# Performance work log

Measured on AMD Instinct MI355X. Metric: run time of the kernel, lower is better.

## Reference

```python
import math
import jax
import jax.numpy as jnp
from jax import lax
import numpy as np

D_MODEL = 1024
BATCH = 8
SEQ = 2048
DEPTH = 2

GRID_W = 64
CTX_LEN = 256
EPS = 1e-6
ROPE_BASE = 10000.0
N_MOD = 9
N_MOD_CTX_LAST = 5
N_BRANCH = 4
BRANCH_W = 512
FFN_HIDDEN = 2816

MLA_HEADS = 4
MLA_NOPE = 128
MLA_ROPE = 64
MLA_V = 128
MLA_Q_RANK = 256
MLA_KV_RANK = 256
MLA_BLOCK = 128
HY_W = 512
HY_EMB = 33
HY_FILT = 64
HY_SHORT = 3
HY_FAST_PCT = 0.3
HY_SLOW_PCT = 1.5
HY_TARGET = 1e-2
S5_W = 512
S5_H = 16
S5_G = S5_W // S5_H
S5_P = 64
NA_HEADS = 8
NA_DIM = 64
NA_WIN_R = 8
NA_WIN_C = 16

IN_SPLITS = (MLA_KV_RANK, MLA_ROPE, NA_HEADS * NA_DIM, NA_HEADS * NA_DIM, S5_W,
             MLA_Q_RANK, NA_HEADS * NA_DIM, 3 * HY_W, N_BRANCH * D_MODEL)
N_KV_SIDE = 5
N_IN = sum(IN_SPLITS)
N_CTX_COLS = sum(IN_SPLITS[:N_KV_SIDE])


def rms_norm(x, g):
    xf = x.astype(jnp.float32)
    y = xf * lax.rsqrt(jnp.mean(xf * xf, axis=-1, keepdims=True) + EPS)
    return (y * g.astype(jnp.float32)).astype(x.dtype)


def split_cols(z, sizes):
    return jnp.split(z, np.cumsum(sizes)[:-1].tolist(), axis=-1)


def modulated_norm(x, g, shift, scale):
    return rms_norm(x, g) * (1 + scale) + shift


def swiglu(h, w_in, w_out):
    a, b = jnp.split(h @ w_in, 2, axis=-1)
    return (jax.nn.silu(a) * b) @ w_out


def ffn_sublayer(x, mods, base, g_pre, g_post, w_in, w_out):
    h = modulated_norm(x, g_pre, mods[base], mods[base + 1])
    return x + 0.5 * mods[base + 2] * rms_norm(swiglu(h, w_in, w_out), g_post)


def axial_rope(x):
    n_tok, r = x.shape[1], x.shape[-1]
    q = r // 4
    t = jnp.arange(n_tok)
    pos = jnp.stack([t // GRID_W, t % GRID_W], axis=-1).astype(jnp.float32)
    inv = ROPE_BASE ** (-jnp.arange(q, dtype=jnp.float32) / q)
    ang = pos[:, :, None] * inv
    cos, sin = jnp.cos(ang)[:, None], jnp.sin(ang)[:, None]
    xr = x.astype(jnp.float32).reshape(x.shape[:-1] + (2, 2, q))
    x1, x2 = xr[..., 0, :], xr[..., 1, :]
    out = jnp.stack([x1 * cos - x2 * sin, x2 * cos + x1 * sin], axis=-2)
    return out.reshape(x.shape).astype(x.dtype)


def attend(q, k, v, scale):
    s = jnp.einsum('bqhe,bkhe->bhqk', q, k, preferred_element_type=jnp.float32) * scale
    p = jax.nn.softmax(s, axis=-1).astype(v.dtype)
    return jnp.einsum('bhqk,bkhe->bqhe', p, v)


def blocked_attention(q, k, v, scale):
    b, n_tok, h, e = q.shape
    nb = n_tok // MLA_BLOCK
    qb = q.reshape(b, nb, MLA_BLOCK, h, e).transpose(1, 0, 2, 3, 4)
    ob = lax.map(lambda qq: attend(qq, k, v, scale), qb)
    return ob.transpose(1, 0, 2, 3, 4).reshape(b, n_tok, h * v.shape[-1])


def mla_q(c_q, g_q, w_uq, rope):
    q = jnp.einsum('blr,rhe->blhe', rms_norm(c_q, g_q), w_uq)
    if not rope:
        return q
    return jnp.concatenate([q[..., :MLA_NOPE], axial_rope(q[..., MLA_NOPE:])], axis=-1)


def mla_kv(c_kv, k_rope, g_kv, w_ukv, rope):
    kv = jnp.einsum('blr,rhe->blhe', rms_norm(c_kv, g_kv), w_ukv)
    kr = k_rope[:, :, None, :]
    if rope:
        kr = axial_rope(kr)
    kr = jnp.broadcast_to(kr, kv.shape[:3] + (MLA_ROPE,))
    return jnp.concatenate([kv[..., :MLA_NOPE], kr], axis=-1), kv[..., MLA_NOPE:]


def neighbourhood_attention(q, k, v, k_c, v_c, rpb):
    b, n_tok, h, e = q.shape
    rows = n_tok // GRID_W
    kr = min(NA_WIN_R, rows)
    r = jnp.arange(rows)
    row_idx = jnp.clip(r - kr // 2, 0, rows - kr)[:, None] + jnp.arange(kr)
    col = jnp.arange(GRID_W)
    c0 = jnp.clip(col - NA_WIN_C // 2, 0, GRID_W - NA_WIN_C)
    in_win = (col[None, :] >= c0[:, None]) & (col[None, :] < c0[:, None] + NA_WIN_C)
    dr = row_idx - r[:, None] + NA_WIN_R - 1
    dc = jnp.clip(col[None, :] - col[:, None] + NA_WIN_C - 1, 0, 2 * NA_WIN_C - 2)
    bias = rpb[:, dr[:, None, :, None], dc[None, :, None, :]].astype(jnp.float32)
    bias = jnp.where(in_win[None, None, :, None, :], bias, -jnp.inf).reshape(h, rows, GRID_W, kr * GRID_W)
    qg = q.reshape(b, rows, GRID_W, h, e)
    kg = k.reshape(b, rows, GRID_W, h, e)[:, row_idx].reshape(b, rows, kr * GRID_W, h, e)
    vg = v.reshape(b, rows, GRID_W, h, e)[:, row_idx].reshape(b, rows, kr * GRID_W, h, e)
    scale = e ** -0.5
    s_ctx = jnp.einsum('brqhe,bkhe->bhrqk', qg, k_c, preferred_element_type=jnp.float32) * scale
    s_loc = jnp.einsum('brqhe,brkhe->bhrqk', qg, kg, preferred_element_type=jnp.float32) * scale + bias
    p = jax.nn.softmax(jnp.concatenate([s_ctx, s_loc], axis=-1), axis=-1).astype(v.dtype)
    n_c = k_c.shape[1]
    o = (jnp.einsum('bhrqk,bkhe->brqhe', p[..., :n_c], v_c)
         + jnp.einsum('bhrqk,brkhe->brqhe', p[..., n_c:], vg))
    return o.reshape(b, n_tok, h * e)


def hyena_filters(n_tok, w1, b1, f1, w2, b2, f2, w3):
    bands = (HY_EMB - 1) // 2
    t = jnp.arange(n_tok, dtype=jnp.float32)
    t01 = jnp.linspace(0.0, 1.0, n_tok, dtype=jnp.float32)[:, None]
    ang = (2.0 * math.pi * t / n_tok)[:, None] * jnp.linspace(1e-4, bands - 1, bands, dtype=jnp.float32)
    z = jnp.concatenate([t01, jnp.cos(ang), -jnp.sin(ang)], axis=-1)
    hf = jnp.sin(f1 * (z @ w1 + b1))
    hf = jnp.sin(f2 * (hf @ w2 + b2))
    hf = (hf @ w3).astype(jnp.float32)
    max_decay = math.log(HY_TARGET) / HY_FAST_PCT
    min_decay = math.log(HY_TARGET) / HY_SLOW_PCT
    deltas = jnp.abs(jnp.linspace(min_decay, max_decay, HY_W, dtype=jnp.float32))
    decay = jnp.exp(-t01 * deltas)
    return hf * jnp.concatenate([decay, decay], axis=-1)


def hyena_stream(z, conv_w, conv_b, bias_d, filt):
    b, n_tok, ch = z.shape
    pad = HY_SHORT // 2
    u = lax.conv_general_dilated(z, conv_w[:, None, :], (1,), [(pad, HY_SHORT - 1 - pad)],
                                 dimension_numbers=('NWC', 'WIO', 'NWC'), feature_group_count=ch) + conv_b
    v, x1, x0 = jnp.split(u, 3, axis=-1)
    s = (v * x1).astype(jnp.float32)
    n_fft = 2 * n_tok
    spec_h = (jnp.fft.rfft(filt[:, :HY_W], n=n_fft, axis=0)
              + jnp.conj(jnp.fft.rfft(filt[:, HY_W:], n=n_fft, axis=0)))
    y = jnp.fft.irfft(jnp.fft.rfft(s, n=n_fft, axis=1) * spec_h, n=n_fft, axis=1)[:, :n_tok]
    y = y + s * bias_d.astype(jnp.float32)
    return (x0.astype(jnp.float32) * y).astype(z.dtype)


def s5_discretize(lam_re, lam_im, log_dt, b_re, b_im):
    lam = lax.complex(jnp.minimum(lam_re.astype(jnp.float32), -1e-4), lam_im.astype(jnp.float32))
    lam_dt = lam * jnp.exp(log_dt.astype(jnp.float32))[..., None]
    lam_bar = jnp.exp(lam_dt)
    b_bar = ((lam_bar - 1.0) / lam)[..., None] * lax.complex(b_re.astype(jnp.float32), b_im.astype(jnp.float32))
    return lam_dt, lam_bar, b_bar


def _lin_combine(e1, e2):
    a1, b1 = e1
    a2, b2 = e2
    return a1 * a2, a2 * b1 + b2


def s5_scan(u, lam_dt, lam_bar, b_bar, s0, reverse):
    bu = jnp.einsum('blgh,gph->blgp', u.astype(jnp.float32).astype(jnp.complex64), b_bar)
    a = jnp.broadcast_to(lam_bar, bu.shape)
    _, xs = lax.associative_scan(_lin_combine, (a, bu), reverse=reverse, axis=1)
    if s0 is not None:
        n_tok = u.shape[1]
        steps = (n_tok - jnp.arange(n_tok) if reverse else jnp.arange(n_tok) + 1).astype(jnp.float32)
        xs = xs + jnp.exp(lam_dt * steps[:, None, None])[None] * s0[:, None]
    return xs


def s5_readout(u, xf, xb, c_re, c_im, d, w_glu, b_glu):
    cm = lax.complex(c_re.astype(jnp.float32), c_im.astype(jnp.float32))
    y = jnp.real(jnp.einsum('blgp,ghp->blgh', xf, cm[0]) + jnp.einsum('blgp,ghp->blgh', xb, cm[1]))
    b, n_tok = u.shape[:2]
    y = y.reshape(b, n_tok, S5_W) + d.astype(jnp.float32) * u.reshape(b, n_tok, S5_W).astype(jnp.float32)
    g = jax.nn.gelu(y).astype(u.dtype)
    ga, gb = jnp.split(g @ w_glu + b_glu, 2, axis=-1)
    return ga * jax.nn.sigmoid(gb)


def merge_branches(branches, gate_pre, w_branch, w_out):
    b, n_tok, _ = gate_pre.shape
    g = jax.nn.sigmoid(gate_pre.reshape(b, n_tok, N_BRANCH, D_MODEL))
    proj = jnp.einsum('blnw,nwd->blnd', jnp.stack(branches, axis=2), w_branch)
    return jnp.sum(g * proj, axis=2) @ w_out


def token_mixer(hc, hl, p, ctx_out):
    b, n_lat, _ = hl.shape
    n_ctx = hc.shape[1]
    zl = split_cols(hl @ p['w_in'], IN_SPLITS)
    if ctx_out:
        zc = split_cols(hc @ p['w_in'], IN_SPLITS)
    else:
        zc = split_cols(hc @ p['w_in'][:, :N_CTX_COLS], IN_SPLITS[:N_KV_SIDE])
    ckv_l, kr_l, nk_l, nv_l, u_l, cq_l, nq_l, hy_l, gt_l = zl
    ckv_c, kr_c, nk_c, nv_c, u_c = zc[:N_KV_SIDE]
    heads = lambda t, n: t.reshape(t.shape[:2] + (n, -1))

    mla_scale = (MLA_NOPE + MLA_ROPE) ** -0.5
    k_c, v_c = mla_kv(ckv_c, kr_c, p['mla_g_kv'], p['mla_w_ukv'], False)
    k_l, v_l = mla_kv(ckv_l, kr_l, p['mla_g_kv'], p['mla_w_ukv'], True)
    q_l = mla_q(cq_l, p['mla_g_q'], p['mla_w_uq'], True)
    a_l = blocked_attention(q_l, jnp.concatenate([k_c, k_l], axis=1),
                            jnp.concatenate([v_c, v_l], axis=1), mla_scale)

    hyp = (p['hy_w1'], p['hy_b1'], p['hy_freq1'], p['hy_w2'], p['hy_b2'], p['hy_freq2'], p['hy_w3'])
    b_l = hyena_stream(hy_l, p['hy_conv_w'], p['hy_conv_b'], p['hy_bias'], hyena_filters(n_lat, *hyp))

    lam_dt, lam_bar, b_bar = s5_discretize(p['s5_lam_re'], p['s5_lam_im'], p['s5_log_dt'],
                                           p['s5_b_re'], p['s5_b_im'])
    uc = u_c.reshape(b, n_ctx, S5_G, S5_H)
# ... rest of the reference not shown
```

## Files before the change

### kernel.hip

```cpp
#define ONE_LAUNCH 1
#include <hip/hip_runtime.h>
#include <hip/hip_bf16.h>
#include <hip/hip_cooperative_groups.h>
#include <cstdio>
namespace cg = cooperative_groups;

typedef unsigned short u16;
using bf16x8 = __attribute__((ext_vector_type(8))) short;
using f32x4 = __attribute__((ext_vector_type(4))) float;
using f32x2 = __attribute__((ext_vector_type(2))) float;
using u32x4 = __attribute__((ext_vector_type(4))) unsigned int;

#define DEV __device__ __forceinline__

constexpr int D = 1024, NB = 8, SEQ = 2048, CTXL = 256;
constexpr int NL = NB * SEQ, NC = NB * CTXL, NT = NL + NC;
constexpr int FH = 2816, NIN = 8256, ZW = 4224;
constexpr int C_CKV = 0, C_KR = 256, C_NK = 320, C_NV = 832, C_U = 1344, C_CQ = 1856, C_NQ = 2112, C_HY = 2624, C_GATE = 4160;
constexpr int KEYS = 2304;
constexpr int NCH = 72;
constexpr int RKL = 4096, RKC = 512;
constexpr int RK_LAYER = 512 * RKL + 512 * RKC;
constexpr int SMEM_BYTES = 77824;
constexpr int SMEM_TOTAL = 2 * SMEM_BYTES + 16;
constexpr float EPS = 1e-6f;

constexpr size_t ws_au(size_t v) { return (v + 255) & ~(size_t)255; }
constexpr size_t OFF_BAR = 0;
constexpr size_t OFF_XC = ws_au(OFF_BAR + (size_t)3456 * 4);
constexpr size_t OFF_MODS = ws_au(OFF_XC + (size_t)NC * D * 4);
constexpr size_t OFF_S5P = ws_au(OFF_MODS + (size_t)2 * 9 * 9216 * 4);
constexpr size_t OFF_S5F = ws_au(OFF_S5P + (size_t)128 * 2304 * 4);
constexpr size_t OFF_S5PB = ws_au(OFF_S5F + (size_t)NB * 32 * 2 * NCH * 64 * 8);
constexpr size_t OFF_S5PC = ws_au(OFF_S5PB + (size_t)128 * 128 * 16 * 2);
constexpr size_t OFF_ROPE = ws_au(OFF_S5PC + (size_t)2 * 32 * 16 * 256 * 2);
constexpr size_t OFF_RK = ws_au(OFF_ROPE + (size_t)2048 * 32 * 8);
constexpr size_t OFF_H = ws_au(OFF_RK + (size_t)2 * RK_LAYER * 2);
constexpr size_t OFF_WM = ws_au(OFF_H + (size_t)NT * D * 2);
constexpr size_t OFF_R = ws_au(OFF_WM + (size_t)12582912 * 2);
constexpr size_t OFF_HID = OFF_R;
constexpr size_t OFF_Y = OFF_R + ws_au((size_t)NT * FH * 2);
constexpr size_t OFF_Z = OFF_R;
constexpr size_t OFF_Q = ws_au(OFF_Z + (size_t)NT * ZW * 2);
constexpr size_t OFF_KB = ws_au(OFF_Q + (size_t)NT * 768 * 2);
constexpr size_t OFF_VT = ws_au(OFF_KB + (size_t)NB * 4 * KEYS * 192 * 2);
constexpr size_t OFF_NVT = ws_au(OFF_VT + (size_t)NB * 4 * 128 * KEYS * 2);
constexpr size_t OFF_BRH = ws_au(OFF_NVT + (size_t)NB * 8 * 64 * KEYS * 2);
constexpr size_t OFF_ST = ws_au(OFF_BRH + (size_t)NT * 512 * 2);
constexpr size_t WS_TOTAL = ws_au(OFF_ST + (size_t)NB * 512 * KEYS * 2);

struct Params {
  const float *x, *c, *ctx, *c_ctx, *w_mod, *b_mod, *norm_g, *ffn_w_in, *ffn_w_out, *w_in, *mla_g_q, *mla_g_kv,
      *mla_w_uq, *mla_w_ukv, *na_rpb, *hy_conv_w, *hy_conv_b, *hy_bias, *hy_w1, *hy_b1, *hy_f1, *hy_w2, *hy_b2,
      *hy_f2, *hy_w3, *s5_lam_re, *s5_lam_im, *s5_log_dt, *s5_b_re, *s5_b_im, *s5_c_re, *s5_c_im, *s5_d, *s5_w_glu,
      *s5_b_glu, *w_branch, *w_out;
  float* out;
  unsigned char* ws;
  __device__ __forceinline__ unsigned* bar() const { return (unsigned*)(ws + OFF_BAR); }
  __device__ __forceinline__ float* xc() const { return (float*)(ws + OFF_XC); }
  __device__ __forceinline__ float* mods() const { return (float*)(ws + OFF_MODS); }
  __device__ __forceinline__ float* S5P() const { return (float*)(ws + OFF_S5P); }
  __device__ __forceinline__ float* S5F() const { return (float*)(ws + OFF_S5F); }
  __device__ __forceinline__ u16* S5PB() const { return (u16*)(ws + OFF_S5PB); }
  __device__ __forceinline__ u16* S5PC() const { return (u16*)(ws + OFF_S5PC); }
  __device__ __forceinline__ float2* ROPE() const { return (float2*)(ws + OFF_ROPE); }
  __device__ __forceinline__ u16* RK() const { return (u16*)(ws + OFF_RK); }
  __device__ __forceinline__ u16* H() const { return (u16*)(ws + OFF_H); }
  __device__ __forceinline__ u16* WM() const { return (u16*)(ws + OFF_WM); }
  __device__ __forceinline__ u16* HID() const { return (u16*)(ws + OFF_HID); }
  __device__ __forceinline__ float* Y() const { return (float*)(ws + OFF_Y); }
  __device__ __forceinline__ u16* Z() const { return (u16*)(ws + OFF_Z); }
  __device__ __forceinline__ u16* Q() const { return (u16*)(ws + OFF_Q); }
  __device__ __forceinline__ u16* Kb() const { return (u16*)(ws + OFF_KB); }
  __device__ __forceinline__ u16* VT() const { return (u16*)(ws + OFF_VT); }
  __device__ __forceinline__ u16* NVT() const { return (u16*)(ws + OFF_NVT); }
  __device__ __forceinline__ u16* BRH() const { return (u16*)(ws + OFF_BRH); }
  __device__ __forceinline__ u16* ST() const { return (u16*)(ws + OFF_ST); }
  __device__ __forceinline__ u16* M() const { return (u16*)(ws + OFF_KB); }
  __device__ __forceinline__ u16* WF() const { return (u16*)(ws + OFF_NVT); }
};

DEV int tidx512() { int t = threadIdx.x; asm volatile("" : "+v"(t)); return t; }
DEV int tidx() { int t = threadIdx.x & 255; asm volatile("" : "+v"(t)); return t; }
typedef __bf16 hwbf16x2 __attribute__((ext_vector_type(2)));
DEV u16 f2bf(float f) { return __builtin_bit_cast(u16, (__bf16)f); }
DEV float bf2f(u16 h) { return __uint_as_float(((unsigned)h) << 16); }
DEV unsigned pack2(float a, float b) {
  const hwbf16x2 r = __builtin_convertvector(f32x2{a, b}, hwbf16x2);
  return __builtin_bit_cast(unsigned, r);
}
DEV float bflo(unsigned u) { return __uint_as_float(u << 16); }
DEV float bfhi(unsigned u) { return __uint_as_float(u & 0xffff0000u); }
DEV float wave_sum(float v) {
#pragma unroll
  for (int o = 32; o > 0; o >>= 1) v += __shfl_xor(v, o);
  return v;
}
DEV float sigmoidf_(float x) { return __builtin_amdgcn_rcpf(1.f + __expf(-x)); }
DEV float siluf_(float x) { return x * __builtin_amdgcn_rcpf(1.f + __expf(-x)); }

template <int NI, bool HEADMAP>
DEV void gemm_core(f32x4 (&acc)[4][NI], const u16* __restrict__ A, int lda, const u16* __restrict__ Bt,
                          int ldk, int K, int baseLo, int baseHi, int stepW, u16* sm, u16*  ) {
  constexpr int BN = NI * 32, HS = BN / 4, LDK = 72;
  constexpr int NBC = BN / 32;
  constexpr int STAGE = (128 + BN) * LDK;
  const int tid = tidx(), lane = tid & 63, w = tid >> 6, wm = w >> 1, wn = w & 1, q = lane & 15, g = lane >> 4;
  const int ar = tid >> 3, akc = tid & 7;
  const u16* Ap = A + (size_t)ar * lda + akc * 8;
  auto browp = [&](int i) __attribute__((always_inline)) {
    const int bn = ar + 32 * i;
    const int bwn = bn / (BN / 2), br = bn % (BN / 2);
    const int grow = (br < HS ? baseLo : baseHi) + bwn * stepW + (br % HS);
    return Bt + (size_t)grow * ldk + akc * 8;
  };
  const u16* Bp0 = browp(0);
  const u16* Bp1 = browp(1);
  const u16* Bp2 = browp(NBC > 2 ? 2 : 0);
// ... 217 lines not shown
    b = r >> 11;
    key = 256 + (r & 2047);
  } else {
    int rr = r - NL;
    b = rr >> 8;
    key = rr & 255;
  }
}
DEV float* xrow_ptr(const Params& p, int r) { return r < NL ? p.out + (size_t)r * D : p.xc() + (size_t)(r - NL) * D; }
DEV const float* mod_ptr(const Params& p, int layer, int r) {
  int m = r < NL ? (r >> 11) : 8;
  return p.mods() + ((size_t)layer * 9 + m) * 9216;
}

DEV void mods_task(const Params& p, int task, unsigned char* smem) {
  float* sAct = (float*)smem;
  float* sRed = sAct + 9 * 1024;
  const int layer = task / 144, cb = task % 144;
  const int tid = tidx();
  __syncthreads();
  for (int i = tid; i < 9 * 1024; i += 256) {
    int r = i >> 10, k = i & 1023;
    float v = r < 8 ? p.c[r * 1024 + k] : p.c_ctx[k];
    sAct[i] = siluf_(v);
  }
  __syncthreads();
  const int col = cb * 64 + (tid & 63), kg = tid >> 6;
  const float* W = p.w_mod + (size_t)layer * 1024 * 9216 + col;
  float acc[9];
#pragma unroll
  for (int r = 0; r < 9; r++) acc[r] = 0.f;
#pragma unroll 1
  for (int k = kg * 256; k < kg * 256 + 256; k += 32) {
    float wv[32];
#pragma unroll
    for (int j = 0; j < 32; j++) wv[j] = W[(size_t)(k + j) * 9216];
#pragma unroll
    for (int j = 0; j < 32; j++)
#pragma unroll
      for (int r = 0; r < 9; r++) acc[r] += sAct[r * 1024 + k + j] * wv[j];
  }
#pragma unroll
  for (int r = 0; r < 9; r++) sRed[(kg * 9 + r) * 64 + (tid & 63)] = acc[r];
  __syncthreads();
  for (int i = tid; i < 9 * 64; i += 256) {
    int r = i >> 6, cc = i & 63;
    float s = sRed[(0 * 9 + r) * 64 + cc] + sRed[(1 * 9 + r) * 64 + cc] + sRed[(2 * 9 + r) * 64 + cc] +
              sRed[(3 * 9 + r) * 64 + cc];
    int gc = cb * 64 + cc;
    p.mods()[((size_t)layer * 9 + r) * 9216 + gc] = s + p.b_mod[layer * 9216 + gc];
  }
}

DEV void rope_task(const Params& p, int task) {
  const int idx = task * 256 + tidx();
  const int t = idx >> 5, e = idx & 31;
  const float pos = (e & 16) ? (float)(t & 63) : (float)(t >> 6);
  const float inv = expf(-(float)(e & 15) * (9.210340371976184f / 16.f));
  float sn, cs;
  sincosf(pos * inv, &sn, &cs);
  p.ROPE()[idx] = make_float2(cs, sn);
}

DEV void s5pre_task(const Params& p, int task) {
  const int idx = task * 256 + tidx();
  const int pp = idx & 63, ldg = idx >> 6;
  float re = fminf(p.s5_lam_re[idx], -1e-4f), im = p.s5_lam_im[idx];
  float dt = expf(p.s5_log_dt[ldg]);
  float er = expf(re * dt), sn, cs;
  sincosf(im * dt, &sn, &cs);
  float lbr = er * cs, lbi = er * sn;
  float e32 = expf(32.f * re * dt), sn32, cs32;
  sincosf(32.f * im * dt, &sn32, &cs32);
  float nr = lbr - 1.f, ni = lbi, den = re * re + im * im;
  float qr = (nr * re + ni * im) / den, qi = (ni * re - nr * im) / den;
  float* o = p.S5P() + (size_t)ldg * 2304 + pp;
  o[0 * 64] = lbr;
  o[1 * 64] = lbi;
  o[2 * 64] = e32 * cs32;
  o[3 * 64] = e32 * sn32;
  const float* bre = p.s5_b_re + (size_t)idx * 16;
  const float* bim = p.s5_b_im + (size_t)idx * 16;
  {
    const int lyr = ldg >> 6, dirr = (ldg >> 5) & 1, gg_ = ldg & 31;
    const float* cre = p.s5_c_re + (size_t)ldg * 16 * 64 + pp;
    const float* cim = p.s5_c_im + (size_t)ldg * 16 * 64 + pp;
    u16* tc = p.S5PC() + ((size_t)(lyr * 32 + gg_) * 16) * 256 + dirr * 128 + pp;
    for (int h = 0; h < 16; h++) {
      tc[h * 256] = f2bf(cre[h * 64]);
      tc[h * 256 + 64] = f2bf(-cim[h * 64]);
    }
  }
  u16* tb_re = p.S5PB() + ((size_t)ldg * 128 + pp) * 16;
  u16* tb_im = p.S5PB() + ((size_t)ldg * 128 + 64 + pp) * 16;
  for (int h = 0; h < 16; h++) {
    float br = bre[h], bi = bim[h];
    const float vr = qr * br - qi * bi, vi = qr * bi + qi * br;
    o[(4 + h * 2) * 64] = vr;
    o[(5 + h * 2) * 64] = vi;
    tb_re[h] = f2bf(vr);
    tb_im[h] = f2bf(vi);
  }
}

DEV void hyfilt_task(const Params& p, int task, unsigned char* smem) {
  float* sz = (float*)smem;
  float* h1 = sz + 8 * 33;
  float* h2 = h1 + 8 * 64;
  const int layer = task / 288, tb = task % 288;
  const bool isctx = tb >= 256;
  const int L = isctx ? CTXL : SEQ;
  const int t0 = (isctx ? tb - 256 : tb) * 8;
  const int tid = tidx();
  __syncthreads();
  for (int i = tid; i < 8 * 33; i += 256) {
    int tl = i / 33, e = i % 33;
// ... 39 lines not shown
      float wf = w3[e * 1024 + c], wb = w3[e * 1024 + 512 + c];
#pragma unroll
      for (int tl = 0; tl < 8; tl++) {
        float hv = h2[tl * 64 + e];
        af[tl] += hv * wf;
        ab[tl] += hv * wb;
      }
    }
    float delta = fabsf(min_decay + (max_decay - min_decay) * ((float)c / 511.f));
    u16* rk = RKb + (size_t)c * RW;
#pragma unroll
    for (int tl = 0; tl < 8; tl++) {
      int t = t0 + tl;
      float t01 = (float)t / (float)(L - 1);
      float dec = expf(-t01 * delta);
      float vf = af[tl] * dec, vb = ab[tl] * dec;
      if (t == 0) {
        rk[Dm] = f2bf(vf + vb + p.hy_bias[layer * 512 + c]);
        rk[2 * L - 1] = 0;
      } else {
        rk[Dm - t] = f2bf(vf);
        rk[Dm + t] = f2bf(vb);
      }
    }
  }
}

DEV void write_h_row(const Params& p, int r, const float (&xv)[16], int layer, int gidx, int shift_c, int scale_c) {
  const int lane = tidx() & 63;
  float ss = 0.f;
#pragma unroll
  for (int i = 0; i < 16; i++) ss += xv[i] * xv[i];
  ss = wave_sum(ss);
  const float rstd = rsqrtf(ss * (1.f / 1024.f) + EPS);
  const float* gg = p.norm_g + ((size_t)layer * 6 + gidx) * 1024;
  const float* md = mod_ptr(p, layer, r);
#pragma unroll
  for (int k = 0; k < 4; k++) {
    const int c0 = k * 256 + lane * 4;
    float4 g4 = *(const float4*)(gg + c0);
    float4 sh = *(const float4*)(md + shift_c * 1024 + c0);
    float4 sc = *(const float4*)(md + scale_c * 1024 + c0);
    float h0 = xv[k * 4 + 0] * rstd * g4.x * (1.f + sc.x) + sh.x;
    float h1 = xv[k * 4 + 1] * rstd * g4.y * (1.f + sc.y) + sh.y;
    float h2 = xv[k * 4 + 2] * rstd * g4.z * (1.f + sc.z) + sh.z;
    float h3 = xv[k * 4 + 3] * rstd * g4.w * (1.f + sc.w) + sh.w;
    uint2 o;
    o.x = pack2(h0, h1);
    o.y = pack2(h2, h3);
    *(uint2*)(p.H() + (size_t)r * D + c0) = o;
  }
}

DEV void norm1_row(const Params& p, int r) {
  const int lane = tidx() & 63;
  const float* xr = xrow_ptr(p, r);
  float xv[16];
#pragma unroll
  for (int k = 0; k < 4; k++) {
    float4 v = *(const float4*)(xr + k * 256 + lane * 4);
    xv[k * 4 + 0] = v.x; xv[k * 4 + 1] = v.y; xv[k * 4 + 2] = v.z; xv[k * 4 + 3] = v.w;
  }
  write_h_row(p, r, xv, 0, 0, 0, 1);
}

DEV void resid_row(const Params& p, int r, int layer, float coef, int gate_c, int gpost, bool wh, int nlayer,
                          int gnext, int shift_c, int scale_c, bool dry = false) {
  const int lane = tidx() & 63;
  float* xr = xrow_ptr(p, r);
  const u16* yr = (const u16*)p.Y() + (size_t)r * D;
  float yv[16], xv[16];
  float ss = 0.f;
#pragma unroll
  for (int k = 0; k < 4; k++) {
    const uint2 v = *(const uint2*)(yr + k * 256 + lane * 4);
    const float y0 = bflo(v.x), y1 = bfhi(v.x), y2 = bflo(v.y), y3 = bfhi(v.y);
    yv[k * 4 + 0] = y0; yv[k * 4 + 1] = y1; yv[k * 4 + 2] = y2; yv[k * 4 + 3] = y3;
    ss += y0 * y0 + y1 * y1 + y2 * y2 + y3 * y3;
  }
  ss = wave_sum(ss);
  const float rstd = rsqrtf(ss * (1.f / 1024.f) + EPS);
  const float* gg = p.norm_g + ((size_t)layer * 6 + gpost) * 1024;
  const float* md = mod_ptr(p, layer, r);
#pragma unroll
  for (int k = 0; k < 4; k++) {
    const int c0 = k * 256 + lane * 4;
    float4 xx = *(const float4*)(xr + c0);
    float4 g4 = *(const float4*)(gg + c0);
    float4 gt = *(const float4*)(md + gate_c * 1024 + c0);
    xx.x += coef * gt.x * (yv[k * 4 + 0] * rstd * g4.x);
    xx.y += coef * gt.y * (yv[k * 4 + 1] * rstd * g4.y);
    xx.z += coef * gt.z * (yv[k * 4 + 2] * rstd * g4.z);
    xx.w += coef * gt.w * (yv[k * 4 + 3] * rstd * g4.w);
    if (!dry) *(float4*)(xr + c0) = xx;
    xv[k * 4 + 0] = xx.x; xv[k * 4 + 1] = xx.y; xv[k * 4 + 2] = xx.z; xv[k * 4 + 3] = xx.w;
  }
  if (wh && !dry) write_h_row(p, r, xv, nlayer, gnext, shift_c, scale_c);
}

DEV void ffn_in_tile(const Params& p, int layer, int which, int tile, int MT, unsigned char* smem) {
  const int mt = tile % MT, nt = tile / MT;
  const int m0 = mt * 256, j0 = nt * 64;
  f32x4 acc[8][4];
  zero_acc8(acc);
  const u16* W = p.WF() + (size_t)which * WF_ELEMS + WF_IN;
  gemm_core2(acc, p.H() + (size_t)m0 * D, D, W, 1024, 1024, j0, FH + j0, 32, (u16*)smem);
  const int lane = tidx() & 63, w = tidx() >> 6, wm = w >> 1, wn = w & 1, q = lane & 15, g = lane >> 4;
#pragma unroll
  for (int mi = 0; mi < 8; mi++) {
    const int tok = m0 + wm * 128 + mi * 16 + q;
#pragma unroll
    for (int ni = 0; ni < 2; ni++) {
      f32x4 a = acc[mi][ni], b = acc[mi][ni + 2];
      const int col = j0 + wn * 32 + ni * 16 + g * 4;
      uint2 o;
      o.x = pack2(siluf_(a[0]) * b[0], siluf_(a[1]) * b[1]);
      o.y = pack2(siluf_(a[2]) * b[2], siluf_(a[3]) * b[3]);
      *(uint2*)(p.HID() + (size_t)tok * FH + col) = o;
    }
  }
}

DEV void gemm_f32out_tile(const Params& p, const u16* A, int lda, const u16* W, int ldb, int K, int tile,
                                 int MT, unsigned char* smem) {
  const int mt = tile % MT, nt = tile / MT;
  const int m0 = mt * 256, n0 = nt * 128;
  f32x4 acc[8][4];
  zero_acc8(acc);
  gemm_core2(acc, A + (size_t)m0 * lda, lda, W, ldb, K, n0, n0 + 32, 64, (u16*)smem);
  const int lane = tidx() & 63, w = tidx() >> 6, wm = w >> 1, wn = w & 1, q = lane & 15, g = lane >> 4;
#pragma unroll
  for (int mi = 0; mi < 8; mi++) {
    const int tok = m0 + wm * 128 + mi * 16 + q;
#pragma unroll
    for (int ni = 0; ni < 4; ni++) {
      const int col = n0 + wn * 64 + ni * 16 + g * 4;
      f32x4 a = acc[mi][ni];
      *(float4*)(p.Y() + (size_t)tok * D + col) = make_float4(a[0], a[1], a[2], a[3]);
    }
  }
// ... 35 lines not shown
DEV void kvup_tile(const Params& p, int layer, int tile, int MT, unsigned char* smem) {
  u16* sA = (u16*)smem;
  u16* sB = sA + 128 * 40;
  const int mt = tile % MT, nt = tile / MT;
  const int m0 = mt * 128, n0 = nt * 128;
  f32x4 acc[4][4];
  zero_acc<4>(acc);
  const u16* W = p.WM() + WM_UKV;
  gemm_core<4, false>(acc, p.Z() + (size_t)m0 * ZW + C_CKV, ZW, W, 256, 256, n0, n0 + 32, 64, sA, sB);
  const int lane = tidx() & 63, w = tidx() >> 6, wm = w >> 1, wn = w & 1, q = lane & 15, g = lane >> 4;
#pragma unroll
  for (int mi = 0; mi < 4; mi++) {
    const int tok = m0 + wm * 64 + mi * 16 + q;
    int b, key;
    row_bk(tok, b, key);
#pragma unroll
    for (int ni = 0; ni < 4; ni++) {
      const int col = n0 + wn * 64 + ni * 16 + g * 4;
      const int hh = col >> 8, e = col & 255;
      f32x4 a = acc[mi][ni];
      uint2 o;
      o.x = pack2(a[0], a[1]);
      o.y = pack2(a[2], a[3]);
      if (e < 128) {
        *(uint2*)(p.Kb() + ((size_t)(b * 4 + hh) * KEYS + key) * 192 + e) = o;
      } else {
        u16* dst = p.VT() + ((size_t)(b * 4 + hh) * 128 + (e - 128)) * KEYS + key;
        dst[0] = (u16)(o.x & 0xffff);
        dst[KEYS] = (u16)(o.x >> 16);
        dst[2 * KEYS] = (u16)(o.y & 0xffff);
        dst[3 * KEYS] = (u16)(o.y >> 16);
      }
    }
  }
}

DEV void qup_tile(const Params& p, int layer, int tile, int MT, unsigned char* smem) {
  u16* sA = (u16*)smem;
  u16* sB = sA + 128 * 40;
  const int mt = tile % MT, nt = tile / MT;
  const int m0 = mt * 128, n0 = nt * 128;
  f32x4 acc[4][4];
  zero_acc<4>(acc);
  const u16* W = p.WM() + WM_UQ;
  gemm_core<4, false>(acc, p.Z() + (size_t)m0 * ZW + C_CQ, ZW, W, 256, 256, n0, n0 + 32, 64, sA, sB);
  const int lane = tidx() & 63, w = tidx() >> 6, wm = w >> 1, wn = w & 1, q = lane & 15, g = lane >> 4;
  const int cb = n0 + wn * 64;
  const bool ropeblk = (cb % 192) == 128;
#pragma unroll
  for (int mi = 0; mi < 4; mi++) {
    const int tok = m0 + wm * 64 + mi * 16 + q;
    f32x4 a0 = acc[mi][0], a1 = acc[mi][1], a2 = acc[mi][2], a3 = acc[mi][3];
    if (ropeblk && tok < NL) {
      const float2* rt = p.ROPE() + (size_t)(tok & 2047) * 32 + g * 4;
#pragma unroll
      for (int j = 0; j < 4; j++) {
        const float2 rr = rt[j], rc = rt[16 + j];
        float x1 = a0[j], x2 = a1[j];
        a0[j] = x1 * rr.x - x2 * rr.y;
        a1[j] = x2 * rr.x + x1 * rr.y;
        x1 = a2[j]; x2 = a3[j];
        a2[j] = x1 * rc.x - x2 * rc.y;
        a3[j] = x2 * rc.x + x1 * rc.y;
      }
    }
    u16* dst = p.Q() + (size_t)tok * 768 + cb + g * 4;
    uint2 o;
    o.x = pack2(a0[0], a0[1]); o.y = pack2(a0[2], a0[3]);
    *(uint2*)(dst) = o;
    o.x = pack2(a1[0], a1[1]); o.y = pack2(a1[2], a1[3]);
    *(uint2*)(dst + 16) = o;
    o.x = pack2(a2[0], a2[1]); o.y = pack2(a2[2], a2[3]);
    *(uint2*)(dst + 32) = o;
    o.x = pack2(a3[0], a3[1]); o.y = pack2(a3[2], a3[3]);
    *(uint2*)(dst + 48) = o;
  }
}

DEV void glu_tile(const Params& p, int layer, int tile, int MT, unsigned char* smem) {
  u16* sA = (u16*)smem;
  u16* sB = sA + 128 * 40;
  const int mt = tile % MT, nt = tile / MT;
  const int m0 = mt * 128, j0 = nt * 64;
  f32x4 acc[4][4];
  zero_acc<4>(acc);
  const u16* W = p.WM() + WM_GLU;
  gemm_core<4, false>(acc, p.Z() + (size_t)m0 * ZW + C_U, ZW, W, 512, 512, j0, 512 + j0, 32, sA, sB);
  const int lane = tidx() & 63, w = tidx() >> 6, wm = w >> 1, wn = w & 1, q = lane & 15, g = lane >> 4;
  const float* bg = p.s5_b_glu + layer * 1024;
#pragma unroll
  for (int mi = 0; mi < 4; mi++) {
    const int tok = m0 + wm * 64 + mi * 16 + q;
#pragma unroll
    for (int ni = 0; ni < 2; ni++) {
      f32x4 a = acc[mi][ni], b = acc[mi][ni + 2];
      const int col = j0 + wn * 32 + ni * 16 + g * 4;
      float r[4];
#pragma unroll
      for (int j = 0; j < 4; j++) r[j] = (a[j] + bg[col + j]) * sigmoidf_(b[j] + bg[512 + col + j]);
      uint2 o;
      o.x = pack2(r[0], r[1]);
      o.y = pack2(r[2], r[3]);
      *(uint2*)(p.Z() + (size_t)tok * ZW + C_HY + col) = o;
    }
  }
}

DEV unsigned char* gate_ptr(const Params& p, int n, int tok) {
  if (n == 0) return (unsigned char*)p.NVT() + (size_t)tok * 1024;
  if (n == 1) return (unsigned char*)p.ST() + (size_t)tok * 1024;
  if (n == 2) return (unsigned char*)p.S5F() + (size_t)tok * 1024;
  return (unsigned char*)p.Z() + (size_t)tok * (ZW * 2);
}

DEV void merge_tile(const Params& p, int layer, int tile, int MT, unsigned char* smem) {
  u16* sA = (u16*)smem;
// ... 271 lines not shown
  __syncthreads();
  gemm8_core(acc, p.H(), p.WM() + WM_WIN, 1024, brow, C_GATE + n0, C_GATE + n0 + 128, (u16*)smem_all);
  const int tx = tidx512();
  const int wid = tx >> 6, lane = tx & 63, wr = wid >> 2, wc = wid & 3, fr = lane & 15, fq = lane >> 4;
  const int br_n = n0 >> 10, d0 = n0 & 1023;
#pragma unroll
  for (int ai = 0; ai < 2; ai++)
#pragma unroll
    for (int m = 0; m < 4; m++) {
      const int tok = brow + ai * 128 + wr * 64 + m * 16 + fr;
      unsigned char* gp = gate_ptr(p, br_n, tok) + d0 + wc * 32 + fq * 4;
#pragma unroll
      for (int bj = 0; bj < 2; bj++)
#pragma unroll
        for (int n = 0; n < 2; n++) {
          const f32x4 a = acc[ai][bj][m][n];
          const unsigned u0 = (unsigned)(sigmoidf_(a[0]) * 255.f + 0.5f), u1 = (unsigned)(sigmoidf_(a[1]) * 255.f + 0.5f);
          const unsigned u2 = (unsigned)(sigmoidf_(a[2]) * 255.f + 0.5f), u3 = (unsigned)(sigmoidf_(a[3]) * 255.f + 0.5f);
          *(unsigned*)(gp + bj * 128 + n * 16) = u0 | (u1 << 8) | (u2 << 16) | (u3 << 24);
        }
    }
}

DEV void mla_norm_row(const Params& p, int layer, int r, bool dry = false) {
  const int lane = tidx() & 63;
  u16* zr = p.Z() + (size_t)r * ZW;
  {
    uint2 v = *(const uint2*)(zr + C_CKV + lane * 4);
    float a0 = bflo(v.x), a1 = bfhi(v.x), a2 = bflo(v.y), a3 = bfhi(v.y);
    float ss = wave_sum(a0 * a0 + a1 * a1 + a2 * a2 + a3 * a3);
    float rstd = rsqrtf(ss * (1.f / 256.f) + EPS);
    float4 g4 = *(const float4*)(p.mla_g_kv + layer * 256 + lane * 4);
    uint2 o;
    o.x = pack2(a0 * rstd * g4.x, a1 * rstd * g4.y);
    o.y = pack2(a2 * rstd * g4.z, a3 * rstd * g4.w);
    if (!dry) *(uint2*)(zr + C_CKV + lane * 4) = o;
  }
  {
    uint2 v = *(const uint2*)(zr + C_CQ + lane * 4);
    float a0 = bflo(v.x), a1 = bfhi(v.x), a2 = bflo(v.y), a3 = bfhi(v.y);
    float ss = wave_sum(a0 * a0 + a1 * a1 + a2 * a2 + a3 * a3);
    float rstd = rsqrtf(ss * (1.f / 256.f) + EPS);
    float4 g4 = *(const float4*)(p.mla_g_q + layer * 256 + lane * 4);
    uint2 o;
    o.x = pack2(a0 * rstd * g4.x, a1 * rstd * g4.y);
    o.y = pack2(a2 * rstd * g4.z, a3 * rstd * g4.w);
    if (!dry) *(uint2*)(zr + C_CQ + lane * 4) = o;
  }
  {
    float xm = bf2f(zr[C_KR + lane]);
    float xo = __shfl_xor(xm, 16);
    float val = xm;
    if (r < NL) {
      const float2 rr = p.ROPE()[(size_t)(r & 2047) * 32 + ((lane >> 5) << 4) + (lane & 15)];
      const float cs = rr.x, sn = rr.y;
      val = (lane & 16) ? (xm * cs + xo * sn) : (xm * cs - xo * sn);
    }
    int b, key;
    row_bk(r, b, key);
    const u16 hv = f2bf(val);
#pragma unroll
    for (int hh = 0; hh < 4; hh++) p.Kb()[((size_t)(b * 4 + hh) * KEYS + key) * 192 + 128 + lane] = hv;
  }
}

template <int DQK, int DV, class BiasF>
DEV void attn_group(const bf16x8 (&qf)[DQK / 32], f32x4 (&o)[DV / 16], float& m, float& l, const u16* k0p,
                    const u16* k1p, const u16* vt, int vts, float scale, BiasF bias) {
  const int lane = tidx() & 63, q = lane & 15, g = lane >> 4;
  f32x4 s0 = {0.f, 0.f, 0.f, 0.f}, s1 = {0.f, 0.f, 0.f, 0.f};
#pragma unroll
  for (int ds = 0; ds < DQK / 32; ds++) {
    bf16x8 kf0 = *(const bf16x8*)(k0p + ds * 32 + g * 8);
    bf16x8 kf1 = *(const bf16x8*)(k1p + ds * 32 + g * 8);
    s0 = __builtin_amdgcn_mfma_f32_16x16x32_bf16(kf0, qf[ds], s0, 0, 0, 0);
    s1 = __builtin_amdgcn_mfma_f32_16x16x32_bf16(kf1, qf[ds], s1, 0, 0, 0);
  }
  float sv[8];
#pragma unroll
  for (int j = 0; j < 4; j++) {
    sv[j] = s0[j] * scale + bias(g * 4 + j);
    sv[4 + j] = s1[j] * scale + bias(16 + g * 4 + j);
  }
  float mx = sv[0];
#pragma unroll
  for (int j = 1; j < 8; j++) mx = fmaxf(mx, sv[j]);
  mx = fmaxf(mx, __shfl_xor(mx, 16));
  mx = fmaxf(mx, __shfl_xor(mx, 32));
  const float mn = fmaxf(m, mx);
  const float alpha = __expf(m - mn);
  m = mn;
  float ps = 0.f;
  float pv[8];
#pragma unroll
  for (int j = 0; j < 8; j++) {
    pv[j] = __expf(sv[j] - mn);
    ps += pv[j];
  }
  l = l * alpha + ps;
  union { bf16x8 v; unsigned u[4]; } pf;
  pf.u[0] = pack2(pv[0], pv[1]);
  pf.u[1] = pack2(pv[2], pv[3]);
  pf.u[2] = pack2(pv[4], pv[5]);
  pf.u[3] = pack2(pv[6], pv[7]);
#pragma unroll
  for (int et = 0; et < DV / 16; et++) {
    const u16* vp = vt + (size_t)(et * 16 + q) * vts + g * 4;
    union { bf16x8 v; uint2 u[2]; } vf;
// ... 738 lines not shown
    bf16x8 x1 = *(const bf16x8*)(XS + (16 + q) * 264 + ks * 32 + gq * 8);
    y0 = __builtin_amdgcn_mfma_f32_16x16x32_bf16(cf.v, x0, y0, 0, 0, 0);
    y1 = __builtin_amdgcn_mfma_f32_16x16x32_bf16(cf.v, x1, y1, 0, 0, 0);
  }
  const float4 d4 = *(const float4*)(p.s5_d + layer * 512 + g * 16 + gq * 4);
  const float dd[4] = {d4.x, d4.y, d4.z, d4.w};
#pragma unroll
  for (int mt = 0; mt < 2; mt++) {
    u16* zp = p.Z() + (size_t)(row0 + mt * 16 + q) * ZW + C_U + g * 16 + gq * 4;
    uint2 uv = *(const uint2*)zp;
    const float uf[4] = {bflo(uv.x), bfhi(uv.x), bflo(uv.y), bfhi(uv.y)};
    float r[4];
#pragma unroll
    for (int j = 0; j < 4; j++) {
      float y = (mt == 0 ? y0[j] : y1[j]) + dd[j] * uf[j];
      float inner = 0.7978845608028654f * (y + 0.044715f * y * y * y);
      r[j] = 0.5f * y * (1.f + tanhf(inner));
    }
    uint2 o;
    o.x = pack2(r[0], r[1]);
    o.y = pack2(r[2], r[3]);
    __syncthreads();
    if (!dry) *(uint2*)zp = o;
  }
}

DEV int xcd_slot64(int v) { return ((v >> 4) << 1) | (v & 1); }
DEV int mla_task_remap(int v) { return (((v >> 1) & 7) << 6) | xcd_slot64(v); }
DEV int na_task_remap(int u) {
  const int v = u & 511, i = u >> 9;
  const int c = (((v >> 1) & 7) << 8) | (i << 6) | xcd_slot64(v);
  const int bh = c >> 5, gr = c & 31;
  return ((bh >> 3) << 8) | (gr << 3) | (bh & 7);
}

#ifndef PH_MASK
#define PH_MASK 0xFFFF
#endif
#define PHON(k) ((PH_MASK >> (k)) & 1)
#ifndef SUB_MASK
#define SUB_MASK 0xFF
#endif
#define SUBON(k) ((SUB_MASK >> (k)) & 1)
#ifndef REPEAT_SUB
#define REPEAT_SUB 0xFF
#endif
#define DRYON(k) (!dry || ((REPEAT_SUB >> (k)) & 1))
DEV void run_phase(const Params& p, const int ph, unsigned char* smem_all, const bool dry = false) {
  const int hb = __builtin_amdgcn_readfirstlane((int)(threadIdx.x >> 8));
  unsigned char* smem = smem_all + hb * SMEM_BYTES;
  const int bid = blockIdx.x * 2 + hb, nb = gridDim.x * 2;
  if (ph == 0) {
    if (!PHON(13)) return;
    {
      const float4* sx = (const float4*)p.x;
      float4* dx = (float4*)p.out;
      for (size_t i = (size_t)bid * 256 + tidx(); i < (size_t)NL * D / 4; i += (size_t)nb * 256) dx[i] = sx[i];
      const float4* sc = (const float4*)p.ctx;
      float4* dc = (float4*)p.xc();
      for (size_t i = (size_t)bid * 256 + tidx(); i < (size_t)NC * D / 4; i += (size_t)nb * 256) dc[i] = sc[i];
    }
    for (int t = bid; t < 288 + WF_TILES; t += nb) {
      if (t < 288) mods_task(p, t, smem);
      else wconv_ffn(p, 0, 0, t - 288, smem);
    }
    return;
  }
  if (ph == 1) {
    if (!PHON(14)) return;
    for (int r = bid * 4 + (tidx() >> 6); r < NT; r += nb * 4) norm1_row(p, r);
    return;
  }
  const int layer = (ph - 2) / 13, k = (ph - 2) % 13;
  const bool last = layer == 1;
  const int MT_ALL = NT / 128, MT_LAT = NL / 128;
  switch (k) {
    case 0: if (PHON(0)) {
      const int MT = MT_ALL / 2, ntile = MT * 22;
      for (int t = blockIdx.x; t < ntile; t += gridDim.x) ffn_in_tile8(p, 0, t, MT, smem_all);
      __syncthreads();
    } break;
    case 1: if (PHON(1)) {
      const int MT = MT_ALL / 2, ntile = MT * 4;
      const u16* W = p.WF() + WF_OUT;
      for (int t = blockIdx.x; t < ntile; t += gridDim.x) f32out_tile8<FH>(p, p.HID(), W, t, MT, smem_all);
      __syncthreads();
      if (layer == 0) {
        const int nlate = max(0, ntile - (int)gridDim.x);
        if ((int)blockIdx.x >= nlate) {
          const int vb = ((int)blockIdx.x - nlate) * 2 + hb, nvb = ((int)gridDim.x - nlate) * 2;
          for (int t = vb; t < 576 + 32 + WM_TILES + 256; t += nvb) {
            if (t < 576) hyfilt_task(p, t, smem);
            else if (t < 608) s5pre_task(p, t - 576);
            else if (t < 608 + WM_TILES) wconv_mixer(p, 0, t - 608, smem);
            else rope_task(p, t - 608 - WM_TILES);
          }
        }
      }
    } break;
    case 2: if (PHON(2)) {
      for (int r = bid * 4 + (tidx() >> 6); r < NT; r += nb * 4) resid_row(p, r, layer, 0.5f, 2, 1, true, layer, 2, 3, 4, dry);
    } break;
    case 3: if (PHON(3)) {
      const int MT = MT_ALL / 2, ntile = MT * 17;
      for (int t = blockIdx.x; t < ntile; t += gridDim.x) inproj_tile8(p, t, MT, smem_all);
      __syncthreads();
    } break;
    case 4: if (PHON(4)) {
      const int n_hp = last ? 2048 : 2304;
      const int n_s5 = (NB * 32 * NCH) / 4;
      const int n_mn = NT / 4;
      const int total = n_hp + n_s5 + n_mn;
      for (int t = bid; t < total; t += nb) {
        if (t < n_hp) { if (DRYON(0)) hypre_tile(p, layer, t, smem); }
        else if (t < n_hp + n_s5) { if (DRYON(1)) s5_pass1_wave(p, layer, (t - n_hp) * 4 + (tidx() >> 6), smem); }
        else if (DRYON(2)) mla_norm_row(p, layer, (t - n_hp - n_s5) * 4 + (tidx() >> 6), dry);
      }
    } break;
    case 5: if (PHON(5)) {
      const int n_hy = last ? 512 : 1024;
      const int n_na = last ? 2048 : 2304;
      const int n_s5 = (NB * 32 * NCH) / 4;
      const int n_kv = MT_ALL * 8;
      const int MTq = last ? MT_LAT : MT_ALL;
      const int n_q = MTq * 6;
      const int total = n_hy + n_na + n_s5 + n_kv + n_q;
      for (int t = bid; t < total; t += nb) {
        int u = t;
        if (u < n_hy) { if (SUBON(0) && DRYON(0)) hyena_task(p, layer, u, smem, dry); continue; }
        u -= n_hy;
        if (u < n_na) { if (SUBON(1) && DRYON(1)) na_attn_block(p, layer, u < 2048 ? na_task_remap(u) : u, smem, dry); continue; }
        u -= n_na;
        if (u < n_s5) {
          const int chunk0 = (u * 4) % NCH;
          if (last && chunk0 < 8) continue;
          if (SUBON(2) && DRYON(2)) s5_pass2_block(p, layer, u, smem, dry);
          continue;
        }
        u -= n_s5;
        if (u < n_kv) { if (SUBON(3) && DRYON(3)) kvup_tile(p, layer, u, MT_ALL, smem); continue; }
        u -= n_kv;
        if (SUBON(4) && DRYON(4)) qup_tile(p, layer, u, MTq, smem);
      }
    } break;
    case 6: if (PHON(6)) {
      const int n_at = last ? 512 : 576;
      const int MT = last ? MT_LAT : MT_ALL;
      const int n_gl = MT * 8;
      const int total = n_at + n_gl;
      {
        const int MTg = MT / 2, ngate = MTg * 16;
        for (int t = blockIdx.x; t < ngate; t += gridDim.x) gate_tile8(p, t, MTg, smem_all);
        __syncthreads();
      }
// ... 164 lines not shown
```

Baseline: 4.455 ms.

## Drop initial input copy and precomputed RoPE table; compute RoPE inline

Removes the phase-0 copy of x and ctx into the residual buffers. The first layer's norm and residual steps now read directly from the input tensors, which avoids a full pass of activation reads and writes. The RoPE cos/sin lookup table and the task that filled it are also removed, and rotations are computed with sincosf inline in the projection epilogue and the MLA norm. This trades table loads for extra transcendental math and relies on the first residual update writing every row before anything else reads the buffer.

```diff
diff --git a/kernel.hip b/kernel.hip
--- a/kernel.hip
+++ b/kernel.hip
@@ -33,8 +33,7 @@
 constexpr size_t OFF_S5F = ws_au(OFF_S5P + (size_t)128 * 2304 * 4);
 constexpr size_t OFF_S5PB = ws_au(OFF_S5F + (size_t)NB * 32 * 2 * NCH * 64 * 8);
 constexpr size_t OFF_S5PC = ws_au(OFF_S5PB + (size_t)128 * 128 * 16 * 2);
-constexpr size_t OFF_ROPE = ws_au(OFF_S5PC + (size_t)2 * 32 * 16 * 256 * 2);
-constexpr size_t OFF_RK = ws_au(OFF_ROPE + (size_t)2048 * 32 * 8);
+constexpr size_t OFF_RK = ws_au(OFF_S5PC + (size_t)2 * 32 * 16 * 256 * 2);
 constexpr size_t OFF_H = ws_au(OFF_RK + (size_t)2 * RK_LAYER * 2);
 constexpr size_t OFF_WM = ws_au(OFF_H + (size_t)NT * D * 2);
 constexpr size_t OFF_R = ws_au(OFF_WM + (size_t)12582912 * 2);
@@ -63,7 +62,6 @@
   __device__ __forceinline__ float* S5F() const { return (float*)(ws + OFF_S5F); }
   __device__ __forceinline__ u16* S5PB() const { return (u16*)(ws + OFF_S5PB); }
   __device__ __forceinline__ u16* S5PC() const { return (u16*)(ws + OFF_S5PC); }
-  __device__ __forceinline__ float2* ROPE() const { return (float2*)(ws + OFF_ROPE); }
   __device__ __forceinline__ u16* RK() const { return (u16*)(ws + OFF_RK); }
   __device__ __forceinline__ u16* H() const { return (u16*)(ws + OFF_H); }
   __device__ __forceinline__ u16* WM() const { return (u16*)(ws + OFF_WM); }
@@ -387,16 +385,6 @@
   }
 }
 
-DEV void rope_task(const Params& p, int task) {
-  const int idx = task * 256 + tidx();
-  const int t = idx >> 5, e = idx & 31;
-  const float pos = (e & 16) ? (float)(t & 63) : (float)(t >> 6);
-  const float inv = expf(-(float)(e & 15) * (9.210340371976184f / 16.f));
-  float sn, cs;
-  sincosf(pos * inv, &sn, &cs);
-  p.ROPE()[idx] = make_float2(cs, sn);
-}
-
 DEV void s5pre_task(const Params& p, int task) {
   const int idx = task * 256 + tidx();
   const int pp = idx & 63, ldg = idx >> 6;
@@ -542,9 +530,10 @@
   }
 }
 
+DEV const float* xin_ptr(const Params& p, int r) { return r < NL ? p.x + (size_t)r * D : p.ctx + (size_t)(r - NL) * D; }
 DEV void norm1_row(const Params& p, int r) {
   const int lane = tidx() & 63;
-  const float* xr = xrow_ptr(p, r);
+  const float* xr = xin_ptr(p, r);
   float xv[16];
 #pragma unroll
   for (int k = 0; k < 4; k++) {
@@ -555,9 +544,10 @@
 }
 
 DEV void resid_row(const Params& p, int r, int layer, float coef, int gate_c, int gpost, bool wh, int nlayer,
-                          int gnext, int shift_c, int scale_c, bool dry = false) {
+                          int gnext, int shift_c, int scale_c, bool dry = false, bool from_input = false) {
   const int lane = tidx() & 63;
   float* xr = xrow_ptr(p, r);
+  const float* xsrc = from_input ? xin_ptr(p, r) : xr;
   const u16* yr = (const u16*)p.Y() + (size_t)r * D;
   float yv[16], xv[16];
   float ss = 0.f;
@@ -575,7 +565,7 @@
 #pragma unroll
   for (int k = 0; k < 4; k++) {
     const int c0 = k * 256 + lane * 4;
-    float4 xx = *(const float4*)(xr + c0);
+    float4 xx = *(const float4*)(xsrc + c0);
     float4 g4 = *(const float4*)(gg + c0);
     float4 gt = *(const float4*)(md + gate_c * 1024 + c0);
     xx.x += coef * gt.x * (yv[k * 4 + 0] * rstd * g4.x);
@@ -717,16 +707,20 @@
     const int tok = m0 + wm * 64 + mi * 16 + q;
     f32x4 a0 = acc[mi][0], a1 = acc[mi][1], a2 = acc[mi][2], a3 = acc[mi][3];
     if (ropeblk && tok < NL) {
-      const float2* rt = p.ROPE() + (size_t)(tok & 2047) * 32 + g * 4;
+      const int t = tok & 2047;
+      const float prow = (float)(t >> 6), pcol = (float)(t & 63);
 #pragma unroll
       for (int j = 0; j < 4; j++) {
-        const float2 rr = rt[j], rc = rt[16 + j];
+        const float inv = expf(-(float)(g * 4 + j) * (9.210340371976184f / 16.f));
+        float sn, cs;
+        sincosf(prow * inv, &sn, &cs);
         float x1 = a0[j], x2 = a1[j];
-        a0[j] = x1 * rr.x - x2 * rr.y;
-        a1[j] = x2 * rr.x + x1 * rr.y;
+        a0[j] = x1 * cs - x2 * sn;
+        a1[j] = x2 * cs + x1 * sn;
+        sincosf(pcol * inv, &sn, &cs);
         x1 = a2[j]; x2 = a3[j];
-        a2[j] = x1 * rc.x - x2 * rc.y;
-        a3[j] = x2 * rc.x + x1 * rc.y;
+        a2[j] = x1 * cs - x2 * sn;
+        a3[j] = x2 * cs + x1 * sn;
       }
     }
     u16* dst = p.Q() + (size_t)tok * 768 + cb + g * 4;
@@ -1104,8 +1098,11 @@
     float xo = __shfl_xor(xm, 16);
     float val = xm;
     if (r < NL) {
-      const float2 rr = p.ROPE()[(size_t)(r & 2047) * 32 + ((lane >> 5) << 4) + (lane & 15)];
-      const float cs = rr.x, sn = rr.y;
+      const int t = r & 2047;
+      const float pos = (lane & 32) ? (float)(t & 63) : (float)(t >> 6);
+      const float inv = expf(-(float)(lane & 15) * (9.210340371976184f / 16.f));
+      float sn, cs;
+      sincosf(pos * inv, &sn, &cs);
       val = (lane & 16) ? (xm * cs + xo * sn) : (xm * cs - xo * sn);
     }
     int b, key;
@@ -1950,14 +1947,6 @@
   const int bid = blockIdx.x * 2 + hb, nb = gridDim.x * 2;
   if (ph == 0) {
     if (!PHON(13)) return;
-    {
-      const float4* sx = (const float4*)p.x;
-      float4* dx = (float4*)p.out;
-      for (size_t i = (size_t)bid * 256 + tidx(); i < (size_t)NL * D / 4; i += (size_t)nb * 256) dx[i] = sx[i];
-      const float4* sc = (const float4*)p.ctx;
-      float4* dc = (float4*)p.xc();
-      for (size_t i = (size_t)bid * 256 + tidx(); i < (size_t)NC * D / 4; i += (size_t)nb * 256) dc[i] = sc[i];
-    }
     for (int t = bid; t < 288 + WF_TILES; t += nb) {
       if (t < 288) mods_task(p, t, smem);
       else wconv_ffn(p, 0, 0, t - 288, smem);
@@ -1987,17 +1976,16 @@
         const int nlate = max(0, ntile - (int)gridDim.x);
         if ((int)blockIdx.x >= nlate) {
           const int vb = ((int)blockIdx.x - nlate) * 2 + hb, nvb = ((int)gridDim.x - nlate) * 2;
-          for (int t = vb; t < 576 + 32 + WM_TILES + 256; t += nvb) {
+          for (int t = vb; t < 576 + 32 + WM_TILES; t += nvb) {
             if (t < 576) hyfilt_task(p, t, smem);
             else if (t < 608) s5pre_task(p, t - 576);
-            else if (t < 608 + WM_TILES) wconv_mixer(p, 0, t - 608, smem);
-            else rope_task(p, t - 608 - WM_TILES);
+            else wconv_mixer(p, 0, t - 608, smem);
           }
         }
       }
     } break;
     case 2: if (PHON(2)) {
-      for (int r = bid * 4 + (tidx() >> 6); r < NT; r += nb * 4) resid_row(p, r, layer, 0.5f, 2, 1, true, layer, 2, 3, 4, dry);
+      for (int r = bid * 4 + (tidx() >> 6); r < NT; r += nb * 4) resid_row(p, r, layer, 0.5f, 2, 1, true, layer, 2, 3, 4, dry, layer == 0);
     } break;
     case 3: if (PHON(3)) {
       const int MT = MT_ALL / 2, ntile = MT * 17;
```

After: 4.402 ms. About the same (-1.2%).
